# Kernel optimization log

Measured on AMD Instinct MI355X. Metric: run time of the kernel, lower is better.

The kernel has to match this reference:

```python
"""Hybrid decoder trunk: DEPTH layers, each with sandwich-normalised macaron SwiGLU FFNs around a
parallel two-mixer token-mixing sub-layer (stick-breaking attention + differential attention with
rotary), merged by per-channel sigmoid gates (Griffin-style), followed by a gated per-layer input
embedding.

Inputs:
  x         (BATCH, SEQ, D_MODEL) float32   residual stream
  p         (DEPTH, BATCH, SEQ, 256) float32 per-layer input embeddings
  positions (BATCH, SEQ) int32              absolute token positions (rotary)
  stacked per-layer parameters with leading DEPTH axis
Output:
  (BATCH, SEQ, D_MODEL) residual stream after DEPTH layers
"""
import math
import jax, jax.numpy as jnp
from jax import lax
import numpy as np

D_MODEL = 1024
BATCH = 4
SEQ = 4096
DEPTH = 4

PLE_DIM = 256
D_FF = 2816
SB_HEADS = 8
SB_HEAD_DIM = 64
DF_HEADS = 4
DF_QK_DIM = 64
DF_V_DIM = 2 * DF_QK_DIM
SB_W = SB_HEADS * SB_HEAD_DIM
DF_QK_W = DF_HEADS * 2 * DF_QK_DIM
DF_W = DF_HEADS * DF_V_DIM
IN_SPLITS = (SB_W, SB_W, SB_W, DF_QK_W, DF_QK_W, DF_W, D_MODEL, D_MODEL)
D_IN = SB_W * 3 + DF_QK_W * 2 + DF_W + 2 * D_MODEL
BLOCK_Q = 128
ROPE_THETA = 10000.0
NORM_EPS = 1e-6
SUBLN_EPS = 1e-5


def rms_norm(x, g, eps=NORM_EPS):
    xf = x.astype(jnp.float32)
    y = xf * lax.rsqrt(jnp.mean(xf * xf, axis=-1, keepdims=True) + eps)
    return (y * g.astype(jnp.float32)).astype(x.dtype)


def swiglu(x, w_gu, w_down):
    g, u = jnp.split(x @ w_gu, 2, axis=-1)
    return (jax.nn.silu(g) * u) @ w_down


def rope(x, positions):
    half = x.shape[-1] // 2
    inv_freq = ROPE_THETA ** (-jnp.arange(half, dtype=jnp.float32) / half)
    ang = positions.astype(jnp.float32)[..., None] * inv_freq
    cos = jnp.cos(ang)[:, :, None, None, :]
    sin = jnp.sin(ang)[:, :, None, None, :]
    x1 = x[..., :half].astype(jnp.float32)
    x2 = x[..., half:].astype(jnp.float32)
    return jnp.concatenate([x1 * cos - x2 * sin, x2 * cos + x1 * sin], axis=-1).astype(x.dtype)


def to_query_blocks(q):
    b, h, s = q.shape[:3]
    qb = q.reshape((b, h, s // BLOCK_Q, BLOCK_Q) + q.shape[3:])
    return jnp.moveaxis(qb, 2, 0)


def from_query_blocks(o):
    nb, b, h, bq, d = o.shape
    return jnp.moveaxis(o, 0, 2).reshape(b, h, nb * bq, d)


def stick_breaking_attention(q, k, v):
    s_len, d = q.shape[2], q.shape[3]
    scale = 1.0 / math.sqrt(d)
    key_pos = jnp.arange(s_len)

    def one_block(args):
        qi, bi = args
        q_pos = bi * BLOCK_Q + jnp.arange(BLOCK_Q)
        strict = key_pos[None, :] < q_pos[:, None]
        z = jnp.einsum('bhqd,bhkd->bhqk', qi, k).astype(jnp.float32) * scale
        log_one_minus = jnp.where(strict, jax.nn.log_sigmoid(-z), 0.0)
        later = lax.cumsum(log_one_minus, axis=3, reverse=True) - log_one_minus
        w = jnp.where(strict, jnp.exp(jax.nn.log_sigmoid(z) + later), 0.0)
        return jnp.einsum('bhqk,bhkd->bhqd', w.astype(v.dtype), v)

    nb = s_len // BLOCK_Q
    out = lax.map(one_block, (to_query_blocks(q), jnp.arange(nb)))
    return from_query_blocks(out)


def differential_attention(q, k, v, lam):
    s_len, d = q.shape[2], q.shape[4]
    scale = 1.0 / math.sqrt(d)
    key_pos = jnp.arange(s_len)

    def one_block(args):
        qi, bi = args
        q_pos = bi * BLOCK_Q + jnp.arange(BLOCK_Q)
        causal = key_pos[None, :] <= q_pos[:, None]
        z = jnp.einsum('bhqcd,bhkcd->bhcqk', qi, k).astype(jnp.float32) * scale
        z = jnp.where(causal, z, -jnp.inf)
        probs = jax.nn.softmax(z, axis=-1)
        a = probs[:, :, 0] - lam * probs[:, :, 1]
        return jnp.einsum('bhqk,bhkd->bhqd', a.astype(v.dtype), v)

    nb = s_len // BLOCK_Q
    out = lax.map(one_block, (to_query_blocks(q), jnp.arange(nb)))
    return from_query_blocks(out)


def setup_inputs(seed: int = 0) -> dict:
    key = jax.random.key(seed)
    ks = jax.random.split(key, 24)
    f32 = jnp.float32

    def w(k, shape, fan_in):
        return jax.random.normal(k, shape, f32) * (fan_in ** -0.5)

    def gain(k, n):
        return 1.0 + 0.05 * jax.random.normal(k, (DEPTH, n), f32)

    offsets = jax.random.randint(ks[2], (BATCH, 1), 0, SEQ, dtype=jnp.int32)
    positions = (jnp.arange(SEQ, dtype=jnp.int32)[None, :] + offsets).astype(jnp.int32)
    return {
        "x": jax.random.normal(ks[0], (BATCH, SEQ, D_MODEL), f32),
        "p": jax.random.normal(ks[1], (DEPTH, BATCH, SEQ, PLE_DIM), f32),
        "positions": positions,
        "ffn1_pre_g": gain(ks[3], D_MODEL),
        "ffn1_w_gu": w(ks[4], (DEPTH, D_MODEL, 2 * D_FF), D_MODEL),
        "ffn1_w_down": w(ks[5], (DEPTH, D_FF, D_MODEL), D_FF),
        "ffn1_post_g": gain(ks[6], D_MODEL),
        "mix_pre_g": gain(ks[7], D_MODEL),
        "w_in": w(ks[8], (DEPTH, D_MODEL, D_IN), D_MODEL),
        "diff_lambda": 0.1 * jax.random.normal(ks[9], (DEPTH, 4, DF_QK_DIM), f32),
        "diff_subln_g": gain(ks[10], DF_V_DIM),
        "w_branch_sb": w(ks[11], (DEPTH, SB_W, D_MODEL), SB_W),
        "w_branch_diff": w(ks[12], (DEPTH, DF_W, D_MODEL), DF_W),
        "w_out": w(ks[13], (DEPTH, D_MODEL, D_MODEL), D_MODEL),
        "mix_post_g": gain(ks[14], D_MODEL),
        "ffn2_pre_g": gain(ks[15], D_MODEL),
        "ffn2_w_gu": w(ks[16], (DEPTH, D_MODEL, 2 * D_FF), D_MODEL),
        "ffn2_w_down": w(ks[17], (DEPTH, D_FF, D_MODEL), D_FF),
        "ffn2_post_g": gain(ks[18], D_MODEL),
        "ple_pre_g": gain(ks[19], D_MODEL),
        "w_ple_gate": w(ks[20], (DEPTH, D_MODEL, D_MODEL), D_MODEL),
        "w_ple_proj": w(ks[21], (DEPTH, PLE_DIM, D_MODEL), PLE_DIM),
        "ple_post_g": gain(ks[22], D_MODEL),
    }


def reference(x, p, positions,
              ffn1_pre_g, ffn1_w_gu, ffn1_w_down, ffn1_post_g,
              mix_pre_g, w_in, diff_lambda, diff_subln_g, w_branch_sb, w_branch_diff, w_out, mix_post_g,
              ffn2_pre_g, ffn2_w_gu, ffn2_w_down, ffn2_post_g,
              ple_pre_g, w_ple_gate, w_ple_proj, ple_post_g):
    b, s, _ = x.shape
    split_at = [int(o) for o in np.cumsum(IN_SPLITS)[:-1]]
    h = x
    for i in range(DEPTH):
        f = swiglu(rms_norm(h, ffn1_pre_g[i]), ffn1_w_gu[i], ffn1_w_down[i])
        h = h + 0.5 * rms_norm(f, ffn1_post_g[i])

        u = rms_norm(h, mix_pre_g[i])
        sb_q, sb_k, sb_v, df_q, df_k, df_v, g_sb, g_df = jnp.split(u @ w_in[i], split_at, axis=-1)

        heads_sb = lambda t: t.reshape(b, s, SB_HEADS, SB_HEAD_DIM).transpose(0, 2, 1, 3)
        o_sb = stick_breaking_attention(heads_sb(sb_q), heads_sb(sb_k), heads_sb(sb_v))
        y_sb = o_sb.transpose(0, 2, 1, 3).reshape(b, s, SB_W) @ w_branch_sb[i]

        lam_init = 0.8 - 0.6 * math.exp(-0.3 * i)
        lp = diff_lambda[i].astype(jnp.float32)
        lam = jnp.exp(jnp.sum(lp[0] * lp[1])) - jnp.exp(jnp.sum(lp[2] * lp[3])) + lam_init
        dq = rope(df_q.reshape(b, s, DF_HEADS, 2, DF_QK_DIM), positions).transpose(0, 2, 1, 3, 4)
        dk = rope(df_k.reshape(b, s, DF_HEADS, 2, DF_QK_DIM), positions).transpose(0, 2, 1, 3, 4)
        dv = df_v.reshape(b, s, DF_HEADS, DF_V_DIM).transpose(0, 2, 1, 3)
        o_df = differential_attention(dq, dk, dv, lam)
        o_df = rms_norm(o_df, diff_subln_g[i], SUBLN_EPS) * (1.0 - lam_init)
        y_df = o_df.transpose(0, 2, 1, 3).reshape(b, s, DF_W) @ w_branch_diff[i]

        merged = jax.nn.sigmoid(g_sb) * y_sb + jax.nn.sigmoid(g_df) * y_df
        h = h + rms_norm(merged @ w_out[i], mix_post_g[i])

        f = swiglu(rms_norm(h, ffn2_pre_g[i]), ffn2_w_gu[i], ffn2_w_down[i])
        h = h + 0.5 * rms_norm(f, ffn2_post_g[i])

        gate = jax.nn.sigmoid(rms_norm(h, ple_pre_g[i]) @ w_ple_gate[i])
        e = (p[i] @ w_ple_proj[i]) * gate
        h = h + rms_norm(e, ple_post_g[i])
    return h
```

## Files before the change

kernel.hip:

```cpp
#include <hip/hip_runtime.h>
#include <hip/hip_cooperative_groups.h>
#include <cstdio>
#include <cstdint>
#include <cmath>
namespace cg = cooperative_groups;
namespace pg8 {
#define PG8_LAS __attribute__((address_space(3)))
typedef unsigned short bf16_t;
typedef short bf16x8 __attribute__((ext_vector_type(8)));
typedef float f32x4 __attribute__((ext_vector_type(4)));
typedef unsigned u32x4 __attribute__((ext_vector_type(4)));
constexpr int BM = 256, BK = 64, HALF = 128, HTB = HALF * BK * 2  , STAGE_BYTES = 8 * HTB, NXCD = 8, WGM = 8;

__host__ __device__ __forceinline__ int lds_byte(int r, int c) { const int st = (r >> 4) * 2 + (c >> 5), rr = r & 15, cc = c & 31, ob = rr * 64 + cc * 2; return st * 1024 + (ob ^ (((ob >> 9) & 1) << 5)); }
__host__ __device__ __forceinline__ void stage_rc(int b, int& R, int& C) { const int st = b / 1024, sb = b % 1024, swz = sb ^ (((sb >> 9) & 1) << 5); R = (st >> 1) * 16 + swz / 64; C = (st & 1) * 32 + (swz % 64) / 2; }
__host__ __device__ __forceinline__ int perm32(int rho) { const int n = rho >> 4, i = rho & 15; return 8 * (i >> 2) + 4 * n + (i & 3); }

struct Unit { int pm, pn; };
struct Gemm { const bf16_t* A; const bf16_t* Bt; int M, N, K; };

struct StaticOrder {
    int nM, nN, nwg, G, c;
    __host__ __device__ void init(int M, int N, int G_, int c_) { nM = M / BM; nN = N / BM; nwg = nM * nN; G = G_; c = c_; }
    __host__ __device__ bool next(int i, Unit& u) const {
// ... 193 lines not shown
struct EpiPlain {
    static constexpr bool PERM = true, AFTER_DRAIN = false;
    bf16_t* O; int ldc;
    __device__ __forceinline__ void operator()(const f32x4 (&acc)[2][2][4][2], const Unit& u, int wr, int wc, int fr, int fq) const {
        const int row0 = u.pm * BM + wr * 64 + fr, col0 = u.pn * BM + wc * 32 + 8 * fq;
#pragma unroll
        for (int ai = 0; ai < 2; ++ai)
#pragma unroll
            for (int m = 0; m < 4; ++m) { bf16_t* rowp = O + (size_t)(row0 + ai * HALF + m * 16) * ldc + col0;
#pragma unroll
                for (int bj = 0; bj < 2; ++bj) *(u32x4*)(rowp + bj * HALF) = pack8(acc[ai][bj][m][0], acc[ai][bj][m][1]); }
    }
};
struct EpiSwiglu {
    static constexpr bool PERM = true, AFTER_DRAIN = false;
    bf16_t* O;
    __device__ __forceinline__ void operator()(const f32x4 (&acc)[2][2][4][2], const Unit& u, int wr, int wc, int fr, int fq) const {
        const int row0 = u.pm * BM + wr * 64 + fr, col0 = u.pn * HALF + wc * 32 + 8 * fq;
#pragma unroll
        for (int ai = 0; ai < 2; ++ai)
#pragma unroll
            for (int m = 0; m < 4; ++m) { bf16_t* rowp = O + (size_t)(row0 + ai * HALF + m * 16) * DFF + col0;
                f32x4 o[2];
#pragma unroll
                for (int n = 0; n < 2; ++n) { const f32x4 g = acc[ai][0][m][n], uu = acc[ai][1][m][n];
#pragma unroll
                    for (int e = 0; e < 4; ++e) o[n][e] = g[e] * sigmoidf_(g[e]) * uu[e]; }
                *(u32x4*)rowp = pack8(o[0], o[1]); }
    }
};
struct EpiWin {
    static constexpr bool PERM = true, AFTER_DRAIN = false;
    bf16_t* R; const float* rope;
    __device__ __forceinline__ void operator()(const f32x4 (&acc)[2][2][4][2], const Unit& u, int wr, int wc, int fr, int fq) const {
        const int pn = u.pn, row0 = u.pm * BM + wr * 64 + fr, cl = wc * 32 + 8 * fq;
        if (pn < 12) {
            const int sec = pn >> 1;
            bf16_t* base = R + (size_t)sec * ((size_t)M * 512) + (pn & 1) * 256 + cl;
            const float sc = (sec == 0) ? 0.125f : ((sec == 3) ? 0.125f * 1.4426950408889634f : 1.0f);
            const bool rp = (sec == 3) || (sec == 4);
#pragma unroll
            for (int ai = 0; ai < 2; ++ai)
#pragma unroll
                for (int m = 0; m < 4; ++m) { const int row = row0 + ai * HALF + m * 16;
                    f32x4 cs0 = {1.f, 0.f, 1.f, 0.f}, cs1 = {1.f, 0.f, 1.f, 0.f};
                    if (rp) { const float* rt = rope + (size_t)row * 64 + (16 * (wc & 1) + 4 * fq) * 2; cs0 = *(const f32x4*)rt; cs1 = *(const f32x4*)(rt + 4); }
                    const f32x4 cc = {cs0[0], cs0[2], cs1[0], cs1[2]}, ss = {cs0[1], cs0[3], cs1[1], cs1[3]};
#pragma unroll
                    for (int bj = 0; bj < 2; ++bj) { const f32x4 x1 = acc[ai][bj][m][0] * sc, x2 = acc[ai][bj][m][1] * sc;
                        const f32x4 y1 = x1 * cc - x2 * ss, y2 = x2 * cc + x1 * ss;
                        *(u32x4*)(base + (size_t)row * 512 + bj * HALF) = pack8(y1, y2); } }
        } else {
            const int t = pn - 12;
            bf16_t* base = R + (size_t)6 * ((size_t)M * 512) + (size_t)(t >> 2) * ((size_t)M * 1024) + (t & 3) * 256 + cl;
#pragma unroll
            for (int ai = 0; ai < 2; ++ai)
#pragma unroll
                for (int m = 0; m < 4; ++m) { const int row = row0 + ai * HALF + m * 16;
#pragma unroll
                    for (int bj = 0; bj < 2; ++bj) { f32x4 v0 = acc[ai][bj][m][0], v1 = acc[ai][bj][m][1];
#pragma unroll
                        for (int e = 0; e < 4; ++e) { v0[e] = sigmoidf_(v0[e]); v1[e] = sigmoidf_(v1[e]); }
                        *(u32x4*)(base + (size_t)row * 1024 + bj * HALF) = pack8(v0, v1); } }
        }
    }
};
template <int MODE> struct EpiTwo {
    static constexpr bool PERM = true, AFTER_DRAIN = false;
    float* tmp; const bf16_t* G; bf16_t* O;
    __device__ __forceinline__ void operator()(const f32x4 (&acc)[2][2][4][2], const Unit& u, int wr, int wc, int fr, int fq) const {
        const int row0 = u.pm * BM + wr * 64 + fr, col0 = u.pn * BM + wc * 32 + 8 * fq;
#pragma unroll
        for (int ai = 0; ai < 2; ++ai)
#pragma unroll
            for (int m = 0; m < 4; ++m) { const size_t off = (size_t)(row0 + ai * HALF + m * 16) * 1024 + col0;
#pragma unroll
                for (int bj = 0; bj < 2; ++bj) { f32x4 v0 = acc[ai][bj][m][0], v1 = acc[ai][bj][m][1]; const size_t o2 = off + bj * HALF;
                    if (MODE == 0 || MODE == 1) { f32x4 g0, g1; unpack8(*(const u32x4*)(G + o2), g0, g1); v0 = v0 * g0; v1 = v1 * g1; }
                    if (MODE == 2) {
#pragma unroll
                        for (int e = 0; e < 4; ++e) { v0[e] = sigmoidf_(v0[e]); v1[e] = sigmoidf_(v1[e]); } }
                    if (MODE == 0 || MODE == 2) { *(f32x4*)(tmp + o2) = v0; *(f32x4*)(tmp + o2 + 4) = v1; }
                    else { const f32x4 t0 = *(const f32x4*)(tmp + o2), t1 = *(const f32x4*)(tmp + o2 + 4);
                        if (MODE == 1) { v0 = v0 + t0; v1 = v1 + t1; } else { v0 = v0 * t0; v1 = v1 * t1; }
                        *(u32x4*)(O + o2) = pack8(v0, v1); } } }
    }
};
}

namespace att {
#define MFMA32(a, b, c) __builtin_amdgcn_mfma_f32_32x32x16_bf16((a), (b), (c), 0, 0, 0)
typedef short v4i16_t __attribute__((ext_vector_type(4)));
__device__ __forceinline__ int crow(int r, int hi) { return (r & 3) + 8 * (r >> 2) + 4 * hi; }
__device__ __forceinline__ s16x4 vtr(LAS const unsigned char* p) { return __builtin_bit_cast(s16x4, __builtin_amdgcn_ds_read_tr16_b64_v4i16((LAS v4i16_t*)p)); }
__device__ __forceinline__ bf16x8 cat8(s16x4 a, s16x4 b) { return (bf16x8){a[0], a[1], a[2], a[3], b[0], b[1], b[2], b[3]}; }
__device__ __forceinline__ bf16x8 packp(const f32x16& p, int s) { u32x4 w; w.x = cvtpk(p[8 * s], p[8 * s + 1]); w.y = cvtpk(p[8 * s + 2], p[8 * s + 3]); w.z = cvtpk(p[8 * s + 4], p[8 * s + 5]); w.w = cvtpk(p[8 * s + 6], p[8 * s + 7]); return __builtin_bit_cast(bf16x8, w); }

__device__ __forceinline__ void df_unit(LAS unsigned char* lds, int b, int h, int qb, const bf16_t* __restrict__ Q, const bf16_t* __restrict__ K, const bf16_t* __restrict__ V, bf16_t* __restrict__ O,
// ... 21 lines not shown
        const int s = kt & 1;
        if (kt + 1 < NT) DF_LOAD(kt + 1);
        if (64 * kt <= qw0 + 31) {
            LAS const unsigned char* kb = lds + s * 32768 + c * 8192 + hi * 1024 + r32 * 16;
            f32x16 p0 = (f32x16){}, p1 = (f32x16){};
#pragma unroll
            for (int d0 = 0; d0 < 4; ++d0) { const bf16x8 a0 = *(LAS const bf16x8*)(kb + d0 * 2048), a1 = *(LAS const bf16x8*)(kb + d0 * 2048 + 512);
                p0 = MFMA32(a0, qr[d0], p0); p1 = MFMA32(a1, qr[d0], p1); }
            if (64 * kt + 63 > qw0) { const int q = qw0 + r32, kb0 = 64 * kt + 4 * hi;
#pragma unroll
                for (int r = 0; r < 16; ++r) { const int key = kb0 + (r & 3) + 8 * (r >> 2); if (key > q) p0[r] = -INFINITY; if (key + 32 > q) p1[r] = -INFINITY; } }
            float mx = fmaxf(p0[0], p1[0]);
#pragma unroll
            for (int r = 1; r < 16; ++r) mx = fmaxf(mx, fmaxf(p0[r], p1[r]));
            mx = fmaxf(mx, __shfl_xor(mx, 32));
            const float mn = fmaxf(m_run, mx), sc = __builtin_amdgcn_exp2f(m_run - mn);
            m_run = mn;
            float rs = 0.f;
#pragma unroll
            for (int r = 0; r < 16; ++r) { p0[r] = __builtin_amdgcn_exp2f(p0[r] - mn); p1[r] = __builtin_amdgcn_exp2f(p1[r] - mn); rs += p0[r] + p1[r]; }
            rs += __shfl_xor(rs, 32);
            l_run = l_run * sc + rs;
#pragma unroll
            for (int r = 0; r < 16; ++r) { const float f = __shfl(sc, crow(r, hi));
#pragma unroll
                for (int d = 0; d < 4; ++d) o[d][r] *= f; }
            bf16x8 pa[4]; pa[0] = packp(p0, 0); pa[1] = packp(p0, 1); pa[2] = packp(p1, 0); pa[3] = packp(p1, 1);
            LAS const unsigned char* vb = lds + s * 32768 + 16384 + ((lane >> 4) & 1) * 32 + (lane & 3) * 8 + (4 * hi + ((lane & 15) >> 2)) * 64;
#pragma unroll
            for (int d = 0; d < 4; ++d)
#pragma unroll
                for (int ks = 0; ks < 4; ++ks) { const s16x4 lo = vtr(vb + (d * 4 + ks) * 1024), hh = vtr(vb + (d * 4 + ks) * 1024 + 512); o[d] = MFMA32(pa[ks], cat8(lo, hh), o[d]); }
        }
        if (kt + 1 < NT) DF_STORE(s ^ 1);
        __syncthreads();
    }
#undef DF_LOAD
#undef DF_STORE
    LAS float* ob = (LAS float*)lds;
    const float linv_own = 1.0f / l_run;
    const float wgt = (c == 1) ? -lam : 1.0f;
// ... 103 lines not shown
            *(LAS unsigned short*)(ost + crow(r + 1, hi) * 144 + (32 * d + r32) * 2) = (unsigned short)(w >> 16); }
    asm volatile("s_waitcnt lgkmcnt(0)" ::: "memory");
#pragma unroll
    for (int j = 0; j < 4; ++j) { const int idx = lane + 64 * j, row = idx >> 3, ch = idx & 7;
        const u32x4 w = *(LAS const u32x4*)(ost + row * 144 + ch * 16);
        *(u32x4*)(O + (rowbase + qw0 + row) * 512 + h * 64 + ch * 8) = w; }
    __syncthreads();
}
}

__device__ __forceinline__ int dest_row(int mode, int c) {
    if (mode == 1) { return (c < DFF) ? (256 * (c >> 7) + (c & 127)) : (256 * ((c - DFF) >> 7) + 128 + ((c - DFF) & 127)); }
    if (mode == 2) { if (c >= 1536 && c < 2560) { const int j = c & 63, half = j >> 5, q = (j & 31) >> 2, e = j & 3; return (c & ~63) + 8 * q + 4 * half + e; } return c; }
    return c;
}
__device__ __forceinline__ void transpose_item(const float* __restrict__ W, int K, int N, bf16_t* __restrict__ WT, int mode, LAS float* scr, int item, int lane) {
    const int nblk = N / 32, kb = item / nblk, nb = item % nblk, k0 = 64 * kb, n0 = 32 * nb;
#pragma unroll 8
    for (int i = 0; i < 32; ++i) { const int kk = 2 * i + (lane >> 5); scr[kk * 33 + (lane & 31)] = W[(size_t)(k0 + kk) * N + n0 + (lane & 31)]; }
    asm volatile("s_waitcnt lgkmcnt(0)" ::: "memory");
    const int c = lane & 7;
#pragma unroll
    for (int j = 0; j < 4; ++j) { const int n = (lane >> 3) + 8 * j; const LAS float* s = scr + (8 * c) * 33 + n;
        u32x4 o; o.x = cvtpk(s[0 * 33], s[1 * 33]); o.y = cvtpk(s[2 * 33], s[3 * 33]); o.z = cvtpk(s[4 * 33], s[5 * 33]); o.w = cvtpk(s[6 * 33], s[7 * 33]);
        *(u32x4*)(WT + (size_t)dest_row(mode, n0 + n) * K + k0 + 8 * c) = o; }
    asm volatile("s_waitcnt lgkmcnt(0)" ::: "memory");
}

template <bool HAS_F, bool WRITE_H, bool WRITE_U>
__device__ __forceinline__ void row_pass(const float* __restrict__ hin, float* __restrict__ hout, const bf16_t* __restrict__ F, float coef, const float* __restrict__ gpost, const float* __restrict__ gpre,
                                         bf16_t* __restrict__ U, int gw, int NGW, int lane_in) {
    int lane = lane_in; asm volatile("" : "+v"(lane));
    f32x4 gp[4], gq[4];
#pragma unroll
    for (int j = 0; j < 4; ++j) { gp[j] = HAS_F ? *(const f32x4*)(gpost + 256 * j + 4 * lane) : (f32x4){0.f, 0.f, 0.f, 0.f}; gq[j] = WRITE_U ? *(const f32x4*)(gpre + 256 * j + 4 * lane) : (f32x4){0.f, 0.f, 0.f, 0.f}; }
    for (int m = gw; m < M; m += NGW) {
        f32x4 hv[4];
#pragma unroll
        for (int j = 0; j < 4; ++j) hv[j] = *(const f32x4*)(hin + (size_t)m * DM + 256 * j + 4 * lane);
        if (HAS_F) {
            f32x4 fv[4]; float ss = 0.f;
#pragma unroll
            for (int j = 0; j < 4; ++j) { const u32x2 w = *(const u32x2*)(F + (size_t)m * DM + 256 * j + 4 * lane); fv[j] = (f32x4){bflo(w.x), bfhi(w.x), bflo(w.y), bfhi(w.y)};
                ss += (fv[j][0] * fv[j][0] + fv[j][1] * fv[j][1]) + (fv[j][2] * fv[j][2] + fv[j][3] * fv[j][3]); }
            const float r = coef / sqrtf(wave_sum(ss) * (1.0f / DM) + 1e-6f);
#pragma unroll
            for (int j = 0; j < 4; ++j) hv[j] = hv[j] + fv[j] * gp[j] * r;
        }
        if (WRITE_H) {
#pragma unroll
            for (int j = 0; j < 4; ++j) *(f32x4*)(hout + (size_t)m * DM + 256 * j + 4 * lane) = hv[j];
        }
        if (WRITE_U) {
            float s2 = 0.f;
#pragma unroll
            for (int j = 0; j < 4; ++j) s2 += (hv[j][0] * hv[j][0] + hv[j][1] * hv[j][1]) + (hv[j][2] * hv[j][2] + hv[j][3] * hv[j][3]);
            const float r2 = 1.0f / sqrtf(wave_sum(s2) * (1.0f / DM) + 1e-6f);
#pragma unroll
            for (int j = 0; j < 4; ++j) { const f32x4 uv = hv[j] * gq[j] * r2; u32x2 w; w.x = cvtpk(uv[0], uv[1]); w.y = cvtpk(uv[2], uv[3]); *(u32x2*)(U + (size_t)m * DM + 256 * j + 4 * lane) = w; }
        }
    }
}

#define XB_TMO      128
#define XB_XCNT(j)  (256  + 64 * (j))
#define XB_XSUB(j)  (1280 + 64 * (j))
#define XB_XGEN(j)  (2304 + 64 * (j))
#define XB_TOP      3328
#define XB_TOPGEN   3392
#define XCD_BAR_WORDS 3456
#define XB_SPIN_CAP (1u << 18)

__device__ __forceinline__ unsigned xb_ld(unsigned* p)              { return __hip_atomic_load(p, __ATOMIC_RELAXED, __HIP_MEMORY_SCOPE_AGENT); }
__device__ __forceinline__ unsigned xb_add(unsigned* p, unsigned v) { return __hip_atomic_fetch_add(p, v, __ATOMIC_RELAXED, __HIP_MEMORY_SCOPE_AGENT); }
// ... 57 lines not shown

__global__ void __launch_bounds__(512, 2) fwd_megakernel(Args a) {
    extern __shared__ __attribute__((aligned(16))) unsigned char lds_raw[];
    LAS unsigned char* lds = (LAS unsigned char*)lds_raw;
    cg::grid_group grid = cg::this_grid();
    const int tid = threadIdx.x, lane = tid & 63, wave = __builtin_amdgcn_readfirstlane(tid >> 6);
    const int G = gridDim.x, bx = blockIdx.x, vcu = (G % 8 == 0) ? (bx % 8) * (G / 8) + bx / 8 : bx;
    const int gw = vcu * 8 + wave, NGW = G * 8;
    unsigned char* ws = a.ws;
    if (tid < 16) ((LAS unsigned*)(lds + LDS_MISC))[tid] = 0u;
    __syncthreads();
    XcdBarrier bar = xcd_barrier_post((unsigned*)(ws + WS_CTL), (volatile LAS unsigned*)(lds + LDS_MISC));
    const float* x = (const float*)a.in[0];
    const float* pin = (const float*)a.in[1];
    const int* positions = (const int*)a.in[2];
    float* hbuf = a.out;
    bf16_t* U = (bf16_t*)(ws + WS_U);
    bf16_t* F = (bf16_t*)(ws + WS_F);
    bf16_t* PB = (bf16_t*)(ws + WS_P);
    float* rope = (float*)(ws + WS_ROPE);
    bf16_t* R = (bf16_t*)(ws + WS_R);
    bf16_t* ACT = (bf16_t*)(ws + WS_R + R_ACT);
    float* TMP = (float*)(ws + WS_R + R_TMP);
    bf16_t* MRG = (bf16_t*)(ws + WS_R + R_MRG);
    bf16_t* GSB = (bf16_t*)(ws + WS_R + R_GSB);
    bf16_t* GDF = (bf16_t*)(ws + WS_R + R_GDF);
    bf16_t* OSB = (bf16_t*)(ws + WS_R + R_OSB);
    bf16_t* ODF = (bf16_t*)(ws + WS_R + R_ODF);

    if (PH & 1) {
        LAS float* scr = (LAS float*)(lds + wave * 16384);
        constexpr int I_GU = (DM / 64) * (2 * DFF / 32), I_D = (DFF / 64) * (DM / 32), I_IN = (DM / 64) * (DIN / 32), I_B = (512 / 64) * (DM / 32), I_O = (DM / 64) * (DM / 32), I_PP = (PLE / 64) * (DM / 32);
        constexpr int I_LAYER = 2 * I_GU + 2 * I_D + I_IN + 2 * I_B + 2 * I_O + I_PP;
        for (int it = gw; it < DEPTH * I_LAYER; it += NGW) {
            const int L = it / I_LAYER; int r = it % I_LAYER;
            bf16_t* wl = (bf16_t*)(ws + WS_W + (size_t)L * LAYER_W);
            if (r < I_GU) { transpose_item((const float*)a.in[4] + (size_t)L * DM * 2 * DFF, DM, 2 * DFF, wl + O_WGU1 / 2, 1, scr, r, lane); continue; } r -= I_GU;
            if (r < I_D) { transpose_item((const float*)a.in[5] + (size_t)L * DFF * DM, DFF, DM, wl + O_WD1 / 2, 0, scr, r, lane); continue; } r -= I_D;
            if (r < I_IN) { transpose_item((const float*)a.in[8] + (size_t)L * DM * DIN, DM, DIN, wl + O_WIN / 2, 2, scr, r, lane); continue; } r -= I_IN;
            if (r < I_B) { transpose_item((const float*)a.in[11] + (size_t)L * 512 * DM, 512, DM, wl + O_WBS / 2, 0, scr, r, lane); continue; } r -= I_B;
            if (r < I_B) { transpose_item((const float*)a.in[12] + (size_t)L * 512 * DM, 512, DM, wl + O_WBD / 2, 0, scr, r, lane); continue; } r -= I_B;
            if (r < I_O) { transpose_item((const float*)a.in[13] + (size_t)L * DM * DM, DM, DM, wl + O_WOUT / 2, 0, scr, r, lane); continue; } r -= I_O;
            if (r < I_GU) { transpose_item((const float*)a.in[16] + (size_t)L * DM * 2 * DFF, DM, 2 * DFF, wl + O_WGU2 / 2, 1, scr, r, lane); continue; } r -= I_GU;
            if (r < I_D) { transpose_item((const float*)a.in[17] + (size_t)L * DFF * DM, DFF, DM, wl + O_WD2 / 2, 0, scr, r, lane); continue; } r -= I_D;
            if (r < I_O) { transpose_item((const float*)a.in[20] + (size_t)L * DM * DM, DM, DM, wl + O_WPG / 2, 0, scr, r, lane); continue; } r -= I_O;
            transpose_item((const float*)a.in[21] + (size_t)L * PLE * DM, PLE, DM, wl + O_WPP / 2, 0, scr, r, lane);
        }
        { const size_t n4 = (size_t)DEPTH * M * PLE / 4; const size_t gt = (size_t)vcu * 512 + tid, NT_ = (size_t)G * 512;
          for (size_t i = gt; i < n4; i += NT_) { const f32x4 v = *(const f32x4*)(pin + 4 * i); u32x2 w; w.x = cvtpk(v[0], v[1]); w.y = cvtpk(v[2], v[3]); *(u32x2*)(PB + 4 * i) = w; } }
        { const int gt = vcu * 512 + tid, NT_ = G * 512;
          for (int i = gt; i < M * 32; i += NT_) { const int m = i >> 5, fi = i & 31; const float ang = __fmul_rn((float)positions[m], a.invf[fi]);
              const double rev = (double)ang * 0.15915494309189533577; const float fr = (float)(rev - rint(rev));
              rope[2 * i] = __builtin_amdgcn_cosf(fr); rope[2 * i + 1] = __builtin_amdgcn_sinf(fr); } }
        row_pass<false, false, true>(x, nullptr, nullptr, 0.f, nullptr, (const float*)a.in[3], U, gw, NGW, lane);
    }
    grid.sync();

    for (int L_ = 0; L_ < DEPTH; ++L_) {
        int L = L_; asm volatile("" : "+s"(L));
        const bf16_t* wl = (const bf16_t*)(ws + WS_W + (size_t)L * LAYER_W);
        const size_t go = (size_t)L * DM;
        if (PH & 2) { pg8::Gemm g{U, wl + O_WGU1 / 2, M, 2 * DFF, DM}; pg8::StaticOrder S; S.init(M, 2 * DFF, G, bx); pg8::EpiSwiglu E{ACT};
          pg8::gemm_phase<pg8::EpiSwiglu, pg8::StaticOrder, true, true>(lds, g, S, E); }
        GRID_SYNC();
        if (PH & 4) { pg8::Gemm g{ACT, wl + O_WD1 / 2, M, DM, DFF}; pg8::StaticOrder S; S.init(M, DM, G, bx); pg8::EpiPlain E{F, DM};
          pg8::gemm_phase<pg8::EpiPlain, pg8::StaticOrder, true, true>(lds, g, S, E); }
        GRID_SYNC();
        if (PH & 8) row_pass<true, true, true>(L == 0 ? x : hbuf, hbuf, F, 0.5f, (const float*)a.in[6] + go, (const float*)a.in[7] + go, U, gw, NGW, lane);
        GRID_SYNC();
        if (PH & 16) { pg8::Gemm g{U, wl + O_WIN / 2, M, DIN, DM}; pg8::StaticOrder S; S.init(M, DIN, G, bx); pg8::EpiWin E{R, rope};
          pg8::gemm_phase<pg8::EpiWin, pg8::StaticOrder, true, true>(lds, g, S, E); }
        GRID_SYNC();
        {
            const float* lp = (const float*)a.in[9] + (size_t)L * 256;
            const float s1 = wave_sum(lp[lane] * lp[64 + lane]), s2 = wave_sum(lp[128 + lane] * lp[192 + lane]);
            const float lam_init = a.lam_init[L], lam = expf(s1) - expf(s2) + lam_init;
            const float* subg = (const float*)a.in[10] + (size_t)L * 128;
            const bf16_t* SBQ = R + (R_SBQ / 2); const bf16_t* SBK = R + (R_SBK / 2); const bf16_t* SBV = R + (R_SBV / 2);
            const bf16_t* DFQ = R + (R_DFQ / 2); const bf16_t* DFK = R + (R_DFK / 2); const bf16_t* DFV = R + (R_DFV / 2);
            for (int rep_ = 0; rep_ < ATT_REP; ++rep_) {
            if (PH & 32) for (int un = vcu; un < 256; un += G) { const int bh = un >> 4, sidx = un & 15;
                att::df_unit(lds, bh >> 2, bh & 3, 31 - sidx, DFQ, DFK, DFV, ODF, lam, 1.0f - lam_init, subg);
                att::df_unit(lds, bh >> 2, bh & 3, sidx, DFQ, DFK, DFV, ODF, lam, 1.0f - lam_init, subg); }
            if (PH & 64) for (int un = vcu; un < 512; un += G) { const int bh = un >> 4, qb = un & 15;
                att::sb_unit(lds, bh >> 3, bh & 7, qb, SBQ, SBK, SBV, OSB); }
            }
        }
        GRID_SYNC();
        if (PH & 128) { pg8::Gemm g{OSB, wl + O_WBS / 2, M, DM, 512}; pg8::StaticOrder S; S.init(M, DM, G, bx); pg8::EpiTwo<0> E{TMP, GSB, nullptr};
          pg8::gemm_phase<pg8::EpiTwo<0>, pg8::StaticOrder, true, true>(lds, g, S, E); }
        if (PH & 128) { pg8::Gemm g{ODF, wl + O_WBD / 2, M, DM, 512}; pg8::StaticOrder S; S.init(M, DM, G, bx); pg8::EpiTwo<1> E{TMP, GDF, MRG};
          pg8::gemm_phase<pg8::EpiTwo<1>, pg8::StaticOrder, true, true>(lds, g, S, E); }
        GRID_SYNC();
        if (PH & 4) { pg8::Gemm g{MRG, wl + O_WOUT / 2, M, DM, DM}; pg8::StaticOrder S; S.init(M, DM, G, bx); pg8::EpiPlain E{F, DM};
          pg8::gemm_phase<pg8::EpiPlain, pg8::StaticOrder, true, true>(lds, g, S, E); }
        GRID_SYNC();
        row_pass<true, true, true>(hbuf, hbuf, F, 1.0f, (const float*)a.in[14] + go, (const float*)a.in[15] + go, U, gw, NGW, lane);
        GRID_SYNC();
        if (PH & 2) { pg8::Gemm g{U, wl + O_WGU2 / 2, M, 2 * DFF, DM}; pg8::StaticOrder S; S.init(M, 2 * DFF, G, bx); pg8::EpiSwiglu E{ACT};
          pg8::gemm_phase<pg8::EpiSwiglu, pg8::StaticOrder, true, true>(lds, g, S, E); }
        GRID_SYNC();
        if (PH & 4) { pg8::Gemm g{ACT, wl + O_WD2 / 2, M, DM, DFF}; pg8::StaticOrder S; S.init(M, DM, G, bx); pg8::EpiPlain E{F, DM};
          pg8::gemm_phase<pg8::EpiPlain, pg8::StaticOrder, true, true>(lds, g, S, E); }
        GRID_SYNC();
        row_pass<true, true, true>(hbuf, hbuf, F, 0.5f, (const float*)a.in[18] + go, (const float*)a.in[19] + go, U, gw, NGW, lane);
        GRID_SYNC();
        if (PH & 256) { pg8::Gemm g{U, wl + O_WPG / 2, M, DM, DM}; pg8::StaticOrder S; S.init(M, DM, G, bx); pg8::EpiTwo<2> E{TMP, nullptr, nullptr};
          pg8::gemm_phase<pg8::EpiTwo<2>, pg8::StaticOrder, true, true>(lds, g, S, E); }
        if (PH & 256) { pg8::Gemm g{PB + (size_t)L * M * PLE, wl + O_WPP / 2, M, DM, PLE}; pg8::StaticOrder S; S.init(M, DM, G, bx); pg8::EpiTwo<3> E{TMP, nullptr, F};
          pg8::gemm_phase<pg8::EpiTwo<3>, pg8::StaticOrder, true, true>(lds, g, S, E); }
        GRID_SYNC();
        if (L + 1 < DEPTH) row_pass<true, true, true>(hbuf, hbuf, F, 1.0f, (const float*)a.in[22] + go, (const float*)a.in[3] + go + DM, U, gw, NGW, lane);
        else row_pass<true, true, false>(hbuf, hbuf, F, 1.0f, (const float*)a.in[22] + go, nullptr, nullptr, gw, NGW, lane);
        if (L + 1 < DEPTH) GRID_SYNC();
    }
}

extern "C" void kernel_launch(void* const* d_in, const int* in_sizes, int n_in, void* d_out, int out_size, void* d_ws, size_t ws_size, hipStream_t stream) {
    static int grid_blocks = 0;
    if (grid_blocks == 0) {
        if (n_in != 23 || out_size != M * DM || ws_size < WS_END) { fprintf(stderr, "kernel_launch: unexpected shapes (n_in %d out %d ws %zu)\n", n_in, out_size, ws_size); grid_blocks = -1; return; }
        int dev = 0, cus = 0, per_cu = 0;
        hipGetDevice(&dev);
        hipDeviceGetAttribute(&cus, hipDeviceAttributeMultiprocessorCount, dev);
        if (hipFuncSetAttribute((const void*)fwd_megakernel, hipFuncAttributeMaxDynamicSharedMemorySize, LDS_BYTES) != hipSuccess) { fprintf(stderr, "kernel_launch: hipFuncSetAttribute failed\n"); grid_blocks = -1; return; }
        if (hipOccupancyMaxActiveBlocksPerMultiprocessor(&per_cu, (const void*)fwd_megakernel, 512, LDS_BYTES) != hipSuccess || per_cu < 1) { fprintf(stderr, "kernel_launch: occupancy query failed (%d)\n", per_cu); per_cu = 1; }
        (void)hipGetLastError();
        grid_blocks = cus * per_cu;
// ... 13 lines not shown
```

Baseline: 5.143 ms.

## Fold norm gains into weights, keep residual in bf16, lazy softmax rescale

Pre-norm gain vectors are folded into the transposed weights. The per-row rsqrt factor is stored separately and applied in the GEMM epilogues, so the residual stream is kept unnormalised in bf16 in U instead of as an fp32 copy plus a normalised bf16 copy. The epilogue TMP scratch buffer is cut from fp32 to bf16. In attention, the running max is only updated, and the accumulator only rescaled, when the new max exceeds the old by more than 8 (log2 units). Together these cut memory traffic in the row passes and epilogues and skip rescale work, at the cost of bf16 rounding of the residual stream between layers, which may hurt accuracy.

```diff
diff --git a/kernel.hip b/kernel.hip
--- a/kernel.hip
+++ b/kernel.hip
@@ -231,16 +231,16 @@
 };
 struct EpiSwiglu {
     static constexpr bool PERM = true, AFTER_DRAIN = false;
-    bf16_t* O;
+    bf16_t* O; const float* rs;
     __device__ __forceinline__ void operator()(const f32x4 (&acc)[2][2][4][2], const Unit& u, int wr, int wc, int fr, int fq) const {
         const int row0 = u.pm * BM + wr * 64 + fr, col0 = u.pn * HALF + wc * 32 + 8 * fq;
 #pragma unroll
         for (int ai = 0; ai < 2; ++ai)
 #pragma unroll
-            for (int m = 0; m < 4; ++m) { bf16_t* rowp = O + (size_t)(row0 + ai * HALF + m * 16) * DFF + col0;
+            for (int m = 0; m < 4; ++m) { bf16_t* rowp = O + (size_t)(row0 + ai * HALF + m * 16) * DFF + col0; const float rv = rs[row0 + ai * HALF + m * 16];
                 f32x4 o[2];
 #pragma unroll
-                for (int n = 0; n < 2; ++n) { const f32x4 g = acc[ai][0][m][n], uu = acc[ai][1][m][n];
+                for (int n = 0; n < 2; ++n) { const f32x4 g = acc[ai][0][m][n] * rv, uu = acc[ai][1][m][n] * rv;
 #pragma unroll
                     for (int e = 0; e < 4; ++e) o[n][e] = g[e] * sigmoidf_(g[e]) * uu[e]; }
                 *(u32x4*)rowp = pack8(o[0], o[1]); }
@@ -248,7 +248,7 @@
 };
 struct EpiWin {
     static constexpr bool PERM = true, AFTER_DRAIN = false;
-    bf16_t* R; const float* rope;
+    bf16_t* R; const float* rope; const float* rs;
     __device__ __forceinline__ void operator()(const f32x4 (&acc)[2][2][4][2], const Unit& u, int wr, int wc, int fr, int fq) const {
         const int pn = u.pn, row0 = u.pm * BM + wr * 64 + fr, cl = wc * 32 + 8 * fq;
         if (pn < 12) {
@@ -259,12 +259,12 @@
 #pragma unroll
             for (int ai = 0; ai < 2; ++ai)
 #pragma unroll
-                for (int m = 0; m < 4; ++m) { const int row = row0 + ai * HALF + m * 16;
+                for (int m = 0; m < 4; ++m) { const int row = row0 + ai * HALF + m * 16; const float scr_ = sc * rs[row];
                     f32x4 cs0 = {1.f, 0.f, 1.f, 0.f}, cs1 = {1.f, 0.f, 1.f, 0.f};
                     if (rp) { const float* rt = rope + (size_t)row * 64 + (16 * (wc & 1) + 4 * fq) * 2; cs0 = *(const f32x4*)rt; cs1 = *(const f32x4*)(rt + 4); }
                     const f32x4 cc = {cs0[0], cs0[2], cs1[0], cs1[2]}, ss = {cs0[1], cs0[3], cs1[1], cs1[3]};
 #pragma unroll
-                    for (int bj = 0; bj < 2; ++bj) { const f32x4 x1 = acc[ai][bj][m][0] * sc, x2 = acc[ai][bj][m][1] * sc;
+                    for (int bj = 0; bj < 2; ++bj) { const f32x4 x1 = acc[ai][bj][m][0] * scr_, x2 = acc[ai][bj][m][1] * scr_;
                         const f32x4 y1 = x1 * cc - x2 * ss, y2 = x2 * cc + x1 * ss;
                         *(u32x4*)(base + (size_t)row * 512 + bj * HALF) = pack8(y1, y2); } }
         } else {
@@ -273,9 +273,9 @@
 #pragma unroll
             for (int ai = 0; ai < 2; ++ai)
 #pragma unroll
-                for (int m = 0; m < 4; ++m) { const int row = row0 + ai * HALF + m * 16;
-#pragma unroll
-                    for (int bj = 0; bj < 2; ++bj) { f32x4 v0 = acc[ai][bj][m][0], v1 = acc[ai][bj][m][1];
+                for (int m = 0; m < 4; ++m) { const int row = row0 + ai * HALF + m * 16; const float rv = rs[row];
+#pragma unroll
+                    for (int bj = 0; bj < 2; ++bj) { f32x4 v0 = acc[ai][bj][m][0] * rv, v1 = acc[ai][bj][m][1] * rv;
 #pragma unroll
                         for (int e = 0; e < 4; ++e) { v0[e] = sigmoidf_(v0[e]); v1[e] = sigmoidf_(v1[e]); }
                         *(u32x4*)(base + (size_t)row * 1024 + bj * HALF) = pack8(v0, v1); } }
@@ -284,21 +284,21 @@
 };
 template <int MODE> struct EpiTwo {
     static constexpr bool PERM = true, AFTER_DRAIN = false;
-    float* tmp; const bf16_t* G; bf16_t* O;
+    bf16_t* tmp; const bf16_t* G; bf16_t* O; const float* rs;
     __device__ __forceinline__ void operator()(const f32x4 (&acc)[2][2][4][2], const Unit& u, int wr, int wc, int fr, int fq) const {
         const int row0 = u.pm * BM + wr * 64 + fr, col0 = u.pn * BM + wc * 32 + 8 * fq;
 #pragma unroll
         for (int ai = 0; ai < 2; ++ai)
 #pragma unroll
-            for (int m = 0; m < 4; ++m) { const size_t off = (size_t)(row0 + ai * HALF + m * 16) * 1024 + col0;
-#pragma unroll
-                for (int bj = 0; bj < 2; ++bj) { f32x4 v0 = acc[ai][bj][m][0], v1 = acc[ai][bj][m][1]; const size_t o2 = off + bj * HALF;
+            for (int m = 0; m < 4; ++m) { const size_t off = (size_t)(row0 + ai * HALF + m * 16) * 1024 + col0; const float rv = (MODE == 2) ? rs[row0 + ai * HALF + m * 16] : 1.0f;
+#pragma unroll
+                for (int bj = 0; bj < 2; ++bj) { f32x4 v0 = acc[ai][bj][m][0] * rv, v1 = acc[ai][bj][m][1] * rv; const size_t o2 = off + bj * HALF;
                     if (MODE == 0 || MODE == 1) { f32x4 g0, g1; unpack8(*(const u32x4*)(G + o2), g0, g1); v0 = v0 * g0; v1 = v1 * g1; }
                     if (MODE == 2) {
 #pragma unroll
                         for (int e = 0; e < 4; ++e) { v0[e] = sigmoidf_(v0[e]); v1[e] = sigmoidf_(v1[e]); } }
-                    if (MODE == 0 || MODE == 2) { *(f32x4*)(tmp + o2) = v0; *(f32x4*)(tmp + o2 + 4) = v1; }
-                    else { const f32x4 t0 = *(const f32x4*)(tmp + o2), t1 = *(const f32x4*)(tmp + o2 + 4);
+                    if (MODE == 0 || MODE == 2) { *(u32x4*)(tmp + o2) = pack8(v0, v1); }
+                    else { f32x4 t0, t1; unpack8(*(const u32x4*)(tmp + o2), t0, t1);
                         if (MODE == 1) { v0 = v0 + t0; v1 = v1 + t1; } else { v0 = v0 * t0; v1 = v1 * t1; }
                         *(u32x4*)(O + o2) = pack8(v0, v1); } } }
     }
@@ -350,17 +350,20 @@
 #pragma unroll
             for (int r = 1; r < 16; ++r) mx = fmaxf(mx, fmaxf(p0[r], p1[r]));
             mx = fmaxf(mx, __shfl_xor(mx, 32));
-            const float mn = fmaxf(m_run, mx), sc = __builtin_amdgcn_exp2f(m_run - mn);
+            const bool grow = mx > m_run + 8.0f;
+            const float mn = grow ? mx : m_run, sc = __builtin_amdgcn_exp2f(m_run - mn);
             m_run = mn;
             float rs = 0.f;
 #pragma unroll
             for (int r = 0; r < 16; ++r) { p0[r] = __builtin_amdgcn_exp2f(p0[r] - mn); p1[r] = __builtin_amdgcn_exp2f(p1[r] - mn); rs += p0[r] + p1[r]; }
             rs += __shfl_xor(rs, 32);
             l_run = l_run * sc + rs;
-#pragma unroll
-            for (int r = 0; r < 16; ++r) { const float f = __shfl(sc, crow(r, hi));
-#pragma unroll
-                for (int d = 0; d < 4; ++d) o[d][r] *= f; }
+            if (__any(grow)) {
+#pragma unroll
+                for (int r = 0; r < 16; ++r) { const float f = __shfl(sc, crow(r, hi));
+#pragma unroll
+                    for (int d = 0; d < 4; ++d) o[d][r] *= f; }
+            }
             bf16x8 pa[4]; pa[0] = packp(p0, 0); pa[1] = packp(p0, 1); pa[2] = packp(p1, 0); pa[3] = packp(p1, 1);
             LAS const unsigned char* vb = lds + s * 32768 + 16384 + ((lane >> 4) & 1) * 32 + (lane & 3) * 8 + (4 * hi + ((lane & 15) >> 2)) * 64;
 #pragma unroll
@@ -494,10 +497,10 @@
     if (mode == 2) { if (c >= 1536 && c < 2560) { const int j = c & 63, half = j >> 5, q = (j & 31) >> 2, e = j & 3; return (c & ~63) + 8 * q + 4 * half + e; } return c; }
     return c;
 }
-__device__ __forceinline__ void transpose_item(const float* __restrict__ W, int K, int N, bf16_t* __restrict__ WT, int mode, LAS float* scr, int item, int lane) {
+__device__ __forceinline__ void transpose_item(const float* __restrict__ W, int K, int N, bf16_t* __restrict__ WT, int mode, LAS float* scr, int item, int lane, const float* __restrict__ gk = nullptr) {
     const int nblk = N / 32, kb = item / nblk, nb = item % nblk, k0 = 64 * kb, n0 = 32 * nb;
 #pragma unroll 8
-    for (int i = 0; i < 32; ++i) { const int kk = 2 * i + (lane >> 5); scr[kk * 33 + (lane & 31)] = W[(size_t)(k0 + kk) * N + n0 + (lane & 31)]; }
+    for (int i = 0; i < 32; ++i) { const int kk = 2 * i + (lane >> 5); const float gg = gk ? gk[k0 + kk] : 1.0f; scr[kk * 33 + (lane & 31)] = W[(size_t)(k0 + kk) * N + n0 + (lane & 31)] * gg; }
     asm volatile("s_waitcnt lgkmcnt(0)" ::: "memory");
     const int c = lane & 7;
 #pragma unroll
@@ -507,37 +510,38 @@
     asm volatile("s_waitcnt lgkmcnt(0)" ::: "memory");
 }
 
-template <bool HAS_F, bool WRITE_H, bool WRITE_U>
-__device__ __forceinline__ void row_pass(const float* __restrict__ hin, float* __restrict__ hout, const bf16_t* __restrict__ F, float coef, const float* __restrict__ gpost, const float* __restrict__ gpre,
-                                         bf16_t* __restrict__ U, int gw, int NGW, int lane_in) {
+template <int MODE>
+__device__ __forceinline__ void row_pass(const float* __restrict__ xin, bf16_t* __restrict__ H, const bf16_t* __restrict__ F, float coef, const float* __restrict__ gpost, float* __restrict__ rs,
+                                         float* __restrict__ fout, int gw, int NGW, int lane_in) {
     int lane = lane_in; asm volatile("" : "+v"(lane));
-    f32x4 gp[4], gq[4];
-#pragma unroll
-    for (int j = 0; j < 4; ++j) { gp[j] = HAS_F ? *(const f32x4*)(gpost + 256 * j + 4 * lane) : (f32x4){0.f, 0.f, 0.f, 0.f}; gq[j] = WRITE_U ? *(const f32x4*)(gpre + 256 * j + 4 * lane) : (f32x4){0.f, 0.f, 0.f, 0.f}; }
+    f32x4 gp[4];
+#pragma unroll
+    for (int j = 0; j < 4; ++j) gp[j] = (MODE != 0) ? *(const f32x4*)(gpost + 256 * j + 4 * lane) : (f32x4){0.f, 0.f, 0.f, 0.f};
     for (int m = gw; m < M; m += NGW) {
         f32x4 hv[4];
-#pragma unroll
-        for (int j = 0; j < 4; ++j) hv[j] = *(const f32x4*)(hin + (size_t)m * DM + 256 * j + 4 * lane);
-        if (HAS_F) {
+        if (MODE == 0) {
+#pragma unroll
+            for (int j = 0; j < 4; ++j) hv[j] = *(const f32x4*)(xin + (size_t)m * DM + 256 * j + 4 * lane);
+        } else {
             f32x4 fv[4]; float ss = 0.f;
 #pragma unroll
             for (int j = 0; j < 4; ++j) { const u32x2 w = *(const u32x2*)(F + (size_t)m * DM + 256 * j + 4 * lane); fv[j] = (f32x4){bflo(w.x), bfhi(w.x), bflo(w.y), bfhi(w.y)};
+                const u32x2 hw = *(const u32x2*)(H + (size_t)m * DM + 256 * j + 4 * lane); hv[j] = (f32x4){bflo(hw.x), bfhi(hw.x), bflo(hw.y), bfhi(hw.y)};
                 ss += (fv[j][0] * fv[j][0] + fv[j][1] * fv[j][1]) + (fv[j][2] * fv[j][2] + fv[j][3] * fv[j][3]); }
             const float r = coef / sqrtf(wave_sum(ss) * (1.0f / DM) + 1e-6f);
 #pragma unroll
             for (int j = 0; j < 4; ++j) hv[j] = hv[j] + fv[j] * gp[j] * r;
         }
-        if (WRITE_H) {
-#pragma unroll
-            for (int j = 0; j < 4; ++j) *(f32x4*)(hout + (size_t)m * DM + 256 * j + 4 * lane) = hv[j];
-        }
-        if (WRITE_U) {
+        if (MODE == 2) {
+#pragma unroll
+            for (int j = 0; j < 4; ++j) *(f32x4*)(fout + (size_t)m * DM + 256 * j + 4 * lane) = hv[j];
+        } else {
             float s2 = 0.f;
 #pragma unroll
-            for (int j = 0; j < 4; ++j) s2 += (hv[j][0] * hv[j][0] + hv[j][1] * hv[j][1]) + (hv[j][2] * hv[j][2] + hv[j][3] * hv[j][3]);
+            for (int j = 0; j < 4; ++j) { s2 += (hv[j][0] * hv[j][0] + hv[j][1] * hv[j][1]) + (hv[j][2] * hv[j][2] + hv[j][3] * hv[j][3]);
+                u32x2 w; w.x = cvtpk(hv[j][0], hv[j][1]); w.y = cvtpk(hv[j][2], hv[j][3]); *(u32x2*)(H + (size_t)m * DM + 256 * j + 4 * lane) = w; }
             const float r2 = 1.0f / sqrtf(wave_sum(s2) * (1.0f / DM) + 1e-6f);
-#pragma unroll
-            for (int j = 0; j < 4; ++j) { const f32x4 uv = hv[j] * gq[j] * r2; u32x2 w; w.x = cvtpk(uv[0], uv[1]); w.y = cvtpk(uv[2], uv[3]); *(u32x2*)(U + (size_t)m * DM + 256 * j + 4 * lane) = w; }
+            if (lane == 0) rs[m] = r2;
         }
     }
 }
@@ -625,14 +629,14 @@
     const float* x = (const float*)a.in[0];
     const float* pin = (const float*)a.in[1];
     const int* positions = (const int*)a.in[2];
-    float* hbuf = a.out;
     bf16_t* U = (bf16_t*)(ws + WS_U);
+    float* RS = (float*)(ws + WS_CTL + 65536);
     bf16_t* F = (bf16_t*)(ws + WS_F);
     bf16_t* PB = (bf16_t*)(ws + WS_P);
     float* rope = (float*)(ws + WS_ROPE);
     bf16_t* R = (bf16_t*)(ws + WS_R);
     bf16_t* ACT = (bf16_t*)(ws + WS_R + R_ACT);
-    float* TMP = (float*)(ws + WS_R + R_TMP);
+    bf16_t* TMP = (bf16_t*)(ws + WS_R + R_TMP);
     bf16_t* MRG = (bf16_t*)(ws + WS_R + R_MRG);
     bf16_t* GSB = (bf16_t*)(ws + WS_R + R_GSB);
     bf16_t* GDF = (bf16_t*)(ws + WS_R + R_GDF);
@@ -646,15 +650,15 @@
         for (int it = gw; it < DEPTH * I_LAYER; it += NGW) {
             const int L = it / I_LAYER; int r = it % I_LAYER;
             bf16_t* wl = (bf16_t*)(ws + WS_W + (size_t)L * LAYER_W);
-            if (r < I_GU) { transpose_item((const float*)a.in[4] + (size_t)L * DM * 2 * DFF, DM, 2 * DFF, wl + O_WGU1 / 2, 1, scr, r, lane); continue; } r -= I_GU;
+            if (r < I_GU) { transpose_item((const float*)a.in[4] + (size_t)L * DM * 2 * DFF, DM, 2 * DFF, wl + O_WGU1 / 2, 1, scr, r, lane, (const float*)a.in[3] + (size_t)L * DM); continue; } r -= I_GU;
             if (r < I_D) { transpose_item((const float*)a.in[5] + (size_t)L * DFF * DM, DFF, DM, wl + O_WD1 / 2, 0, scr, r, lane); continue; } r -= I_D;
-            if (r < I_IN) { transpose_item((const float*)a.in[8] + (size_t)L * DM * DIN, DM, DIN, wl + O_WIN / 2, 2, scr, r, lane); continue; } r -= I_IN;
+            if (r < I_IN) { transpose_item((const float*)a.in[8] + (size_t)L * DM * DIN, DM, DIN, wl + O_WIN / 2, 2, scr, r, lane, (const float*)a.in[7] + (size_t)L * DM); continue; } r -= I_IN;
             if (r < I_B) { transpose_item((const float*)a.in[11] + (size_t)L * 512 * DM, 512, DM, wl + O_WBS / 2, 0, scr, r, lane); continue; } r -= I_B;
             if (r < I_B) { transpose_item((const float*)a.in[12] + (size_t)L * 512 * DM, 512, DM, wl + O_WBD / 2, 0, scr, r, lane); continue; } r -= I_B;
             if (r < I_O) { transpose_item((const float*)a.in[13] + (size_t)L * DM * DM, DM, DM, wl + O_WOUT / 2, 0, scr, r, lane); continue; } r -= I_O;
-            if (r < I_GU) { transpose_item((const float*)a.in[16] + (size_t)L * DM * 2 * DFF, DM, 2 * DFF, wl + O_WGU2 / 2, 1, scr, r, lane); continue; } r -= I_GU;
+            if (r < I_GU) { transpose_item((const float*)a.in[16] + (size_t)L * DM * 2 * DFF, DM, 2 * DFF, wl + O_WGU2 / 2, 1, scr, r, lane, (const float*)a.in[15] + (size_t)L * DM); continue; } r -= I_GU;
             if (r < I_D) { transpose_item((const float*)a.in[17] + (size_t)L * DFF * DM, DFF, DM, wl + O_WD2 / 2, 0, scr, r, lane); continue; } r -= I_D;
-            if (r < I_O) { transpose_item((const float*)a.in[20] + (size_t)L * DM * DM, DM, DM, wl + O_WPG / 2, 0, scr, r, lane); continue; } r -= I_O;
+            if (r < I_O) { transpose_item((const float*)a.in[20] + (size_t)L * DM * DM, DM, DM, wl + O_WPG / 2, 0, scr, r, lane, (const float*)a.in[19] + (size_t)L * DM); continue; } r -= I_O;
             transpose_item((const float*)a.in[21] + (size_t)L * PLE * DM, PLE, DM, wl + O_WPP / 2, 0, scr, r, lane);
         }
         { const size_t n4 = (size_t)DEPTH * M * PLE / 4; const size_t gt = (size_t)vcu * 512 + tid, NT_ = (size_t)G * 512;
@@ -663,7 +667,7 @@
           for (int i = gt; i < M * 32; i += NT_) { const int m = i >> 5, fi = i & 31; const float ang = __fmul_rn((float)positions[m], a.invf[fi]);
               const double rev = (double)ang * 0.15915494309189533577; const float fr = (float)(rev - rint(rev));
               rope[2 * i] = __builtin_amdgcn_cosf(fr); rope[2 * i + 1] = __builtin_amdgcn_sinf(fr); } }
-        row_pass<false, false, true>(x, nullptr, nullptr, 0.f, nullptr, (const float*)a.in[3], U, gw, NGW, lane);
+        row_pass<0>(x, U, nullptr, 0.f, nullptr, RS, nullptr, gw, NGW, lane);
     }
     grid.sync();
 
@@ -671,15 +675,15 @@
         int L = L_; asm volatile("" : "+s"(L));
         const bf16_t* wl = (const bf16_t*)(ws + WS_W + (size_t)L * LAYER_W);
         const size_t go = (size_t)L * DM;
-        if (PH & 2) { pg8::Gemm g{U, wl + O_WGU1 / 2, M, 2 * DFF, DM}; pg8::StaticOrder S; S.init(M, 2 * DFF, G, bx); pg8::EpiSwiglu E{ACT};
+        if (PH & 2) { pg8::Gemm g{U, wl + O_WGU1 / 2, M, 2 * DFF, DM}; pg8::StaticOrder S; S.init(M, 2 * DFF, G, bx); pg8::EpiSwiglu E{ACT, RS};
           pg8::gemm_phase<pg8::EpiSwiglu, pg8::StaticOrder, true, true>(lds, g, S, E); }
         GRID_SYNC();
         if (PH & 4) { pg8::Gemm g{ACT, wl + O_WD1 / 2, M, DM, DFF}; pg8::StaticOrder S; S.init(M, DM, G, bx); pg8::EpiPlain E{F, DM};
           pg8::gemm_phase<pg8::EpiPlain, pg8::StaticOrder, true, true>(lds, g, S, E); }
         GRID_SYNC();
-        if (PH & 8) row_pass<true, true, true>(L == 0 ? x : hbuf, hbuf, F, 0.5f, (const float*)a.in[6] + go, (const float*)a.in[7] + go, U, gw, NGW, lane);
-        GRID_SYNC();
-        if (PH & 16) { pg8::Gemm g{U, wl + O_WIN / 2, M, DIN, DM}; pg8::StaticOrder S; S.init(M, DIN, G, bx); pg8::EpiWin E{R, rope};
+        row_pass<1>(nullptr, U, F, 0.5f, (const float*)a.in[6] + go, RS, nullptr, gw, NGW, lane);
+        GRID_SYNC();
+        if (PH & 16) { pg8::Gemm g{U, wl + O_WIN / 2, M, DIN, DM}; pg8::StaticOrder S; S.init(M, DIN, G, bx); pg8::EpiWin E{R, rope, RS};
           pg8::gemm_phase<pg8::EpiWin, pg8::StaticOrder, true, true>(lds, g, S, E); }
         GRID_SYNC();
         {
@@ -698,31 +702,31 @@
             }
         }
         GRID_SYNC();
-        if (PH & 128) { pg8::Gemm g{OSB, wl + O_WBS / 2, M, DM, 512}; pg8::StaticOrder S; S.init(M, DM, G, bx); pg8::EpiTwo<0> E{TMP, GSB, nullptr};
+        if (PH & 128) { pg8::Gemm g{OSB, wl + O_WBS / 2, M, DM, 512}; pg8::StaticOrder S; S.init(M, DM, G, bx); pg8::EpiTwo<0> E{TMP, GSB, nullptr, nullptr};
           pg8::gemm_phase<pg8::EpiTwo<0>, pg8::StaticOrder, true, true>(lds, g, S, E); }
-        if (PH & 128) { pg8::Gemm g{ODF, wl + O_WBD / 2, M, DM, 512}; pg8::StaticOrder S; S.init(M, DM, G, bx); pg8::EpiTwo<1> E{TMP, GDF, MRG};
+        if (PH & 128) { pg8::Gemm g{ODF, wl + O_WBD / 2, M, DM, 512}; pg8::StaticOrder S; S.init(M, DM, G, bx); pg8::EpiTwo<1> E{TMP, GDF, MRG, nullptr};
           pg8::gemm_phase<pg8::EpiTwo<1>, pg8::StaticOrder, true, true>(lds, g, S, E); }
         GRID_SYNC();
         if (PH & 4) { pg8::Gemm g{MRG, wl + O_WOUT / 2, M, DM, DM}; pg8::StaticOrder S; S.init(M, DM, G, bx); pg8::EpiPlain E{F, DM};
           pg8::gemm_phase<pg8::EpiPlain, pg8::StaticOrder, true, true>(lds, g, S, E); }
         GRID_SYNC();
-        row_pass<true, true, true>(hbuf, hbuf, F, 1.0f, (const float*)a.in[14] + go, (const float*)a.in[15] + go, U, gw, NGW, lane);
-        GRID_SYNC();
-        if (PH & 2) { pg8::Gemm g{U, wl + O_WGU2 / 2, M, 2 * DFF, DM}; pg8::StaticOrder S; S.init(M, 2 * DFF, G, bx); pg8::EpiSwiglu E{ACT};
+        row_pass<1>(nullptr, U, F, 1.0f, (const float*)a.in[14] + go, RS, nullptr, gw, NGW, lane);
+        GRID_SYNC();
+        if (PH & 2) { pg8::Gemm g{U, wl + O_WGU2 / 2, M, 2 * DFF, DM}; pg8::StaticOrder S; S.init(M, 2 * DFF, G, bx); pg8::EpiSwiglu E{ACT, RS};
           pg8::gemm_phase<pg8::EpiSwiglu, pg8::StaticOrder, true, true>(lds, g, S, E); }
         GRID_SYNC();
         if (PH & 4) { pg8::Gemm g{ACT, wl + O_WD2 / 2, M, DM, DFF}; pg8::StaticOrder S; S.init(M, DM, G, bx); pg8::EpiPlain E{F, DM};
           pg8::gemm_phase<pg8::EpiPlain, pg8::StaticOrder, true, true>(lds, g, S, E); }
         GRID_SYNC();
-        row_pass<true, true, true>(hbuf, hbuf, F, 0.5f, (const float*)a.in[18] + go, (const float*)a.in[19] + go, U, gw, NGW, lane);
-        GRID_SYNC();
-        if (PH & 256) { pg8::Gemm g{U, wl + O_WPG / 2, M, DM, DM}; pg8::StaticOrder S; S.init(M, DM, G, bx); pg8::EpiTwo<2> E{TMP, nullptr, nullptr};
+        row_pass<1>(nullptr, U, F, 0.5f, (const float*)a.in[18] + go, RS, nullptr, gw, NGW, lane);
+        GRID_SYNC();
+        if (PH & 256) { pg8::Gemm g{U, wl + O_WPG / 2, M, DM, DM}; pg8::StaticOrder S; S.init(M, DM, G, bx); pg8::EpiTwo<2> E{TMP, nullptr, nullptr, RS};
           pg8::gemm_phase<pg8::EpiTwo<2>, pg8::StaticOrder, true, true>(lds, g, S, E); }
-        if (PH & 256) { pg8::Gemm g{PB + (size_t)L * M * PLE, wl + O_WPP / 2, M, DM, PLE}; pg8::StaticOrder S; S.init(M, DM, G, bx); pg8::EpiTwo<3> E{TMP, nullptr, F};
+        if (PH & 256) { pg8::Gemm g{PB + (size_t)L * M * PLE, wl + O_WPP / 2, M, DM, PLE}; pg8::StaticOrder S; S.init(M, DM, G, bx); pg8::EpiTwo<3> E{TMP, nullptr, F, nullptr};
           pg8::gemm_phase<pg8::EpiTwo<3>, pg8::StaticOrder, true, true>(lds, g, S, E); }
         GRID_SYNC();
-        if (L + 1 < DEPTH) row_pass<true, true, true>(hbuf, hbuf, F, 1.0f, (const float*)a.in[22] + go, (const float*)a.in[3] + go + DM, U, gw, NGW, lane);
-        else row_pass<true, true, false>(hbuf, hbuf, F, 1.0f, (const float*)a.in[22] + go, nullptr, nullptr, gw, NGW, lane);
+        if (L + 1 < DEPTH) row_pass<1>(nullptr, U, F, 1.0f, (const float*)a.in[22] + go, RS, nullptr, gw, NGW, lane);
+        else row_pass<2>(nullptr, U, F, 1.0f, (const float*)a.in[22] + go, nullptr, a.out, gw, NGW, lane);
         if (L + 1 < DEPTH) GRID_SYNC();
     }
 }
```

Result: no change. 5.114 ms (-0.6%).
